# Kernel optimization log

Hardware: AMD Instinct MI355X
Metric: run time of the kernel (lower is better)

## Reference

```python
import jax, jax.numpy as jnp
from jax import lax
import numpy as np

D_MODEL = 1024
BATCH = 4
SEQ = 4096
DEPTH = 2
DEC_BATCH = 8
DEC_SEQ = 32

CHUNK = 64
D_A = D_MODEL
CONV_A_W = 3
D_B = D_MODEL
CONV_B_W = 4
LRU_BLOCKS = 8
LRU_BW = D_B // LRU_BLOCKS
LRU_C = 8.0
D_C = D_MODEL
C_HEADS = 8
C_HD = D_C // C_HEADS
PEER_HEADS = 8
PEER_DQ = 256
PEER_DH = PEER_DQ // 2
N_KEYS = 128
N_EXPERTS = N_KEYS * N_KEYS
PEER_TOPK = 16
PEER_BLOCK = 128
ALPHA = (2.0 * DEPTH) ** 0.25
BETA = (8.0 * DEPTH) ** -0.25
LN_EPS = 1e-5
RMS_EPS = 1e-6
IN_SPLITS = (D_A, D_A, D_A, D_B, D_B, D_C, D_C, D_C, D_C, D_MODEL, D_MODEL, D_MODEL)
IN_COLS = sum(IN_SPLITS)


def layer_norm(x, g, b):
    xf = x.astype(jnp.float32)
    mu = jnp.mean(xf, axis=-1, keepdims=True)
    var = jnp.mean(jnp.square(xf - mu), axis=-1, keepdims=True)
    return ((xf - mu) * lax.rsqrt(var + LN_EPS) * g + b).astype(x.dtype)


def causal_dwconv(u, past, w):
    width = w.shape[0]
    t_len = u.shape[1]
    full = jnp.concatenate([past.astype(u.dtype), u], axis=1)
    y = sum(full[:, k:k + t_len] * w[k] for k in range(width))
    return y, full[:, full.shape[1] - (width - 1):]


def rg_lru(x, w_a, b_a, w_x, b_x, lam, h0):
    bsz, t_len, _ = x.shape
    xf = x.astype(jnp.float32)
    xb = xf.reshape(bsz, t_len, LRU_BLOCKS, LRU_BW)
    r = jax.nn.sigmoid(jnp.einsum('btni,nij->btnj', xb, w_a).reshape(bsz, t_len, D_B) + b_a)
    gi = jax.nn.sigmoid(jnp.einsum('btni,nij->btnj', xb, w_x).reshape(bsz, t_len, D_B) + b_x)
    log_a = -LRU_C * r * jax.nn.softplus(-lam.astype(jnp.float32))
    a = jnp.exp(log_a)
    u = jnp.sqrt(-jnp.expm1(2.0 * log_a)) * (gi * xf)
    u = u.at[:, 0].add(a[:, 0] * h0.astype(jnp.float32))

    def combine(left, right):
        a1, b1 = left
        a2, b2 = right
        return a1 * a2, a2 * b1 + b2

    _, h = lax.associative_scan(combine, (a, u), axis=1)
    return h.astype(x.dtype), h[:, -1].astype(x.dtype)


def hgrn2_chunk(s0, blk):
    q, k, v, logf = blk
    l_len = q.shape[1]
    b = jnp.cumsum(logf, axis=1)
    mask = jnp.tril(jnp.ones((l_len, l_len), dtype=bool))
    diff = b[:, :, None] - b[:, None, :]
    decay = jnp.exp(jnp.where(mask[None, :, :, None, None], diff, -jnp.inf))
    att = jnp.einsum('bthd,bshd,btshd->bhts', q, k, decay)
    o = (jnp.einsum('bthd,bhde->bthe', q * jnp.exp(b), s0)
         + jnp.einsum('bhts,bshe->bthe', att, v))
    b_last = b[:, -1]
    s_new = (jnp.exp(b_last)[..., None] * s0
             + jnp.einsum('bshd,bshe->bhde', k * jnp.exp(b_last[:, None] - b), v))
    return s_new, o


def hgrn2(q, k, v, logf, s0):
    bsz, t_len, nh, _ = q.shape
    l_len = min(CHUNK, t_len)
    n_chunks = t_len // l_len

    def to_chunks(t):
        return t.reshape(bsz, n_chunks, l_len, nh, t.shape[-1]).swapaxes(0, 1)

    s_t, o = lax.scan(hgrn2_chunk, s0, (to_chunks(q), to_chunks(k), to_chunks(v), to_chunks(logf)))
    o = o.swapaxes(0, 1).reshape(bsz, t_len, nh, o.shape[-1])
    return o, s_t


def peer_block(xt, wq, keys, u_tab, v_tab):
    n = xt.shape[0]
    q = (xt @ wq).reshape(n, PEER_HEADS, 2, PEER_DH)
    s = jnp.einsum('nhpd,hpkd->nhpk', q, keys).astype(jnp.float32)
    sv, si = lax.top_k(s, PEER_TOPK)
    cand = (sv[:, :, 0, :, None] + sv[:, :, 1, None, :]).reshape(n, PEER_HEADS, PEER_TOPK * PEER_TOPK)
    cid = (si[:, :, 0, :, None] * N_KEYS + si[:, :, 1, None, :]).reshape(n, PEER_HEADS, PEER_TOPK * PEER_TOPK)
    top_s, top_p = lax.top_k(cand, PEER_TOPK)
    expert = jnp.take_along_axis(cid, top_p, axis=-1)
    g = jax.nn.softmax(top_s, axis=-1)
    h = jax.nn.gelu(jnp.einsum('nd,nhkd->nhk', xt, u_tab[expert]), approximate=False)
    return jnp.einsum('nhk,nhkd->nd', (g * h).astype(xt.dtype), v_tab[expert])


def peer(x, wq, keys, u_tab, v_tab):
    bsz, t_len, d = x.shape
    n = bsz * t_len
    blk = PEER_BLOCK if n % PEER_BLOCK == 0 else n
    xt = x.reshape(n // blk, blk, d)
    out = lax.map(lambda t: peer_block(t, wq, keys, u_tab, v_tab), xt)
    return out.reshape(bsz, t_len, d)


def trunk_layer(x, past_a, past_b, h0, s0, lb, w_in, b_in, conv_a_w, conv_b_w, conv_b_b,
                lru_wa, lru_ba, lru_wx, lru_bx, lru_lambda, hgrn_norm_g, w_out_a, w_out_b,
                w_out_c, w_o, ln1_g, ln1_b, peer_wq, peer_keys, peer_u, peer_v, ln2_g, ln2_b):
    bsz, t_len, _ = x.shape
    z = x @ w_in + b_in
    split_points = np.cumsum(IN_SPLITS)[:-1].tolist()
    a_b, a_c, a_x, b_x, b_g, c_q, c_f, c_i, c_g, g_a, g_b, g_c = jnp.split(z, split_points, axis=-1)

    conv_a, new_a = causal_dwconv(a_c * a_x, past_a, conv_a_w)
    y_a = (a_b * conv_a) @ w_out_a

    conv_b, new_b = causal_dwconv(b_x, past_b, conv_b_w)
    lru_out, h_t = rg_lru(conv_b + conv_b_b, lru_wa, lru_ba, lru_wx, lru_bx, lru_lambda, h0)
    y_b = (jax.nn.gelu(b_g, approximate=False) * lru_out) @ w_out_b

    def heads(t):
        return t.astype(jnp.float32).reshape(bsz, t_len, C_HEADS, C_HD)

    lb_h = lb.reshape(C_HEADS, C_HD)
    f = lb_h + (1.0 - lb_h) * jax.nn.sigmoid(heads(c_f))
    o, s_t = hgrn2(jax.nn.silu(heads(c_q)), 1.0 - f, heads(c_i), jnp.log(f), s0.astype(jnp.float32))
    o = o * lax.rsqrt(jnp.mean(jnp.square(o), axis=-1, keepdims=True) + RMS_EPS) * hgrn_norm_g
    o = o * jax.nn.silu(heads(c_g))
    y_c = o.reshape(bsz, t_len, D_C).astype(x.dtype) @ w_out_c

    merged = jax.nn.sigmoid(g_a) * y_a + jax.nn.sigmoid(g_b) * y_b + jax.nn.sigmoid(g_c) * y_c
    x = layer_norm(ALPHA * x + merged @ w_o, ln1_g, ln1_b)
    x = layer_norm(ALPHA * x + peer(x, peer_wq, peer_keys, peer_u, peer_v), ln2_g, ln2_b)
    return x, new_a, new_b, h_t, s_t.astype(x.dtype)


def setup_inputs(seed: int = 0) -> dict:
    key = jax.random.key(seed)
    ks = jax.random.split(key, 32)
    nrm = jax.random.normal
    f32 = jnp.float32
    a0 = jax.random.uniform(ks[15], (DEPTH, D_B), f32, 0.9, 0.999)
    a_root = a0 ** (1.0 / LRU_C)
    lru_lambda = jnp.log(a_root) - jnp.log1p(-a_root)
    return {
        'x_prompt': nrm(ks[0], (BATCH, SEQ, D_MODEL), f32),
        'x_sample': nrm(ks[1], (DEC_BATCH, DEC_SEQ, D_MODEL), f32),
        'state_conv_a': nrm(ks[2], (DEPTH, DEC_BATCH, CONV_A_W - 1, D_A), f32),
        'state_conv_b': nrm(ks[3], (DEPTH, DEC_BATCH, CONV_B_W - 1, D_B), f32),
        'state_lru': 0.5 * nrm(ks[4], (DEPTH, DEC_BATCH, D_B), f32),
        'state_hgrn': 0.5 * nrm(ks[5], (DEPTH, DEC_BATCH, C_HEADS, C_HD, C_HD), f32),
        'w_in': nrm(ks[6], (DEPTH, D_MODEL, IN_COLS), f32) * D_MODEL ** -0.5,
        'b_in': 0.02 * nrm(ks[7], (DEPTH, IN_COLS), f32),
        'conv_a_w': nrm(ks[8], (DEPTH, CONV_A_W, D_A), f32) * CONV_A_W ** -0.5,
        'conv_b_w': nrm(ks[9], (DEPTH, CONV_B_W, D_B), f32) * CONV_B_W ** -0.5,
        'conv_b_b': 0.02 * nrm(ks[10], (DEPTH, D_B), f32),
        'lru_wa': nrm(ks[11], (DEPTH, LRU_BLOCKS, LRU_BW, LRU_BW), f32) * LRU_BW ** -0.5,
        'lru_ba': 0.02 * nrm(ks[12], (DEPTH, D_B), f32),
        'lru_wx': nrm(ks[13], (DEPTH, LRU_BLOCKS, LRU_BW, LRU_BW), f32) * LRU_BW ** -0.5,
        'lru_bx': 0.02 * nrm(ks[14], (DEPTH, D_B), f32),
        'lru_lambda': lru_lambda,
        'hgrn_lb_logits': 0.5 * nrm(ks[16], (DEPTH, D_C), f32),
        'hgrn_norm_g': 1.0 + 0.05 * nrm(ks[17], (DEPTH, C_HD), f32),
        'w_out_a': nrm(ks[18], (DEPTH, D_A, D_MODEL), f32) * D_A ** -0.5,
        'w_out_b': nrm(ks[19], (DEPTH, D_B, D_MODEL), f32) * D_B ** -0.5,
        'w_out_c': nrm(ks[20], (DEPTH, D_C, D_MODEL), f32) * D_C ** -0.5,
        'w_o': nrm(ks[21], (DEPTH, D_MODEL, D_MODEL), f32) * (BETA * D_MODEL ** -0.5),
        'ln1_g': 1.0 + 0.05 * nrm(ks[22], (DEPTH, D_MODEL), f32),
        'ln1_b': 0.02 * nrm(ks[23], (DEPTH, D_MODEL), f32),
        'peer_wq': nrm(ks[24], (DEPTH, D_MODEL, PEER_HEADS * PEER_DQ), f32) * D_MODEL ** -0.5,
        'peer_keys': nrm(ks[25], (DEPTH, PEER_HEADS, 2, N_KEYS, PEER_DH), f32) * PEER_DH ** -0.5,
        'peer_u': nrm(ks[26], (DEPTH, N_EXPERTS, D_MODEL), f32) * D_MODEL ** -0.5,
        'peer_v': nrm(ks[27], (DEPTH, N_EXPERTS, D_MODEL), f32) * (BETA * PEER_HEADS ** -0.5),
        'ln2_g': 1.0 + 0.05 * nrm(ks[28], (DEPTH, D_MODEL), f32),
        'ln2_b': 0.02 * nrm(ks[29], (DEPTH, D_MODEL), f32),
    }


def reference(x_prompt, x_sample, state_conv_a, state_conv_b, state_lru, state_hgrn,
              w_in, b_in, conv_a_w, conv_b_w, conv_b_b, lru_wa, lru_ba, lru_wx, lru_bx,
              lru_lambda, hgrn_lb_logits, hgrn_norm_g, w_out_a, w_out_b, w_out_c, w_o,
              ln1_g, ln1_b, peer_wq, peer_keys, peer_u, peer_v, ln2_g, ln2_b):
    p = jax.nn.softmax(hgrn_lb_logits.astype(jnp.float32), axis=0)
    lbs = jnp.cumsum(p, axis=0) - p[0]
    xp, xs = x_prompt, x_sample
    bp = xp.shape[0]
    pa_l, pb_l, ph_l, ps_l = [], [], [], []
    sa_l, sb_l, sh_l, ss_l = [], [], [], []
    for l in range(DEPTH):
        lp = (w_in[l], b_in[l], conv_a_w[l], conv_b_w[l], conv_b_b[l], lru_wa[l], lru_ba[l],
              lru_wx[l], lru_bx[l], lru_lambda[l], hgrn_norm_g[l], w_out_a[l], w_out_b[l],
              w_out_c[l], w_o[l], ln1_g[l], ln1_b[l], peer_wq[l], peer_keys[l], peer_u[l],
              peer_v[l], ln2_g[l], ln2_b[l])
        xp, pa, pb, ph, ps = trunk_layer(
            xp,
            jnp.zeros((bp, CONV_A_W - 1, D_A), xp.dtype),
            jnp.zeros((bp, CONV_B_W - 1, D_B), xp.dtype),
            jnp.zeros((bp, D_B), xp.dtype),
            jnp.zeros((bp, C_HEADS, C_HD, C_HD), xp.dtype),
            lbs[l], *lp)
        xs, sa, sb, sh, ss = trunk_layer(
            xs, state_conv_a[l], state_conv_b[l], state_lru[l], state_hgrn[l], lbs[l], *lp)
        pa_l.append(pa); pb_l.append(pb); ph_l.append(ph); ps_l.append(ps)
        sa_l.append(sa); sb_l.append(sb); sh_l.append(sh); ss_l.append(ss)
    return (xp, xs,
            jnp.stack(pa_l), jnp.stack(pb_l), jnp.stack(ph_l), jnp.stack(ps_l),
            jnp.stack(sa_l), jnp.stack(sb_l), jnp.stack(sh_l), jnp.stack(ss_l))
```

## Files before the change

### kernel.hip

```cpp
#include <hip/hip_runtime.h>
#include <hip/hip_bf16.h>
#include <hip/hip_cooperative_groups.h>
#include <cstdio>
namespace cg = cooperative_groups;

typedef unsigned short bfu;
using bf16x8 = __attribute__((ext_vector_type(8))) short;
using f32x4 = __attribute__((ext_vector_type(4))) float;
#define DEVI __device__ __forceinline__

constexpr float ALPHA = 1.41421356237f;
constexpr int NCOL = 12288;

constexpr size_t O_WIN = 0;
constexpr size_t O_WOA = O_WIN + 25165824;
constexpr size_t O_WOB = O_WOA + 2097152;
constexpr size_t O_WOC = O_WOB + 2097152;
constexpr size_t O_WO = O_WOC + 2097152;
constexpr size_t O_WQ = O_WO + 2097152;
constexpr size_t O_KEYS = O_WQ + 4194304;
constexpr size_t O_LRU = O_KEYS + 524288;
constexpr size_t O_UTB = O_LRU + 524288;
constexpr size_t O_VTB = O_UTB + 33554432;
constexpr size_t O_LBS = O_VTB + 33554432;
// ... 14 lines not shown
constexpr size_t O_SC = O_QP + 34603008;

constexpr long OUT_YS = 16777216;
constexpr long OUT_CAP = 17039360;
constexpr long OUT_CBP = 17055744;
constexpr long OUT_LRP = 17080320;
constexpr long OUT_HGP = 17088512;
constexpr long OUT_CAS = 18137088;
constexpr long OUT_CBS = 18169856;
constexpr long OUT_LRS = 18219008;
constexpr long OUT_HGS = 18235392;

struct Params {
  const float* in[30];
  float* out;
  char* ws;
};

DEVI bfu f2b(float f) {
  unsigned u = __float_as_uint(f);
  u += 0x7FFFu + ((u >> 16) & 1u);
  return (bfu)(u >> 16);
}
DEVI float b2f(bfu b) { return __uint_as_float(((unsigned)b) << 16); }
DEVI float sigmoidf_(float x) { return 1.f / (1.f + __expf(-x)); }
DEVI float siluf_(float x) { return x / (1.f + __expf(-x)); }
DEVI float geluf_(float x) { return 0.5f * x * (1.f + erff(x * 0.70710678118f)); }
DEVI float wave_sum(float v) {
#pragma unroll
  for (int o = 32; o; o >>= 1) v += __shfl_xor(v, o);
  return v;
}

DEVI int ltid() { int t = threadIdx.x; asm volatile("" : "+v"(t)); return t; }
struct TokInfo { int sample, seq, t; };
DEVI TokInfo tokinfo(int it) {
  TokInfo r;
  if (it < 8192) { r.sample = 0; r.seq = it >> 12; r.t = it & 4095; }
  else if (it < 8448) { int q = it - 8192; r.sample = 1; r.seq = q >> 5; r.t = q & 31; }
  else { int q = it - 8448; r.sample = 0; r.seq = 2 + (q >> 12); r.t = q & 4095; }
  return r;
}
DEVI float* xrow(const Params& P, int it) {
  TokInfo ti = tokinfo(it);
  return ti.sample ? P.out + OUT_YS + (long)(ti.seq * 32 + ti.t) * 1024
                   : P.out + (long)(ti.seq * 4096 + ti.t) * 1024;
}

DEVI void stage_tile(const bfu* __restrict__ g, int ld, int k0, char* lds, int tid) {
#pragma unroll
  for (int i = 0; i < 4; ++i) {
    int b = tid * 16 + i * 4096;
    int r = b >> 7, cp = (b >> 4) & 7, gc = cp ^ (r & 7);
    __builtin_amdgcn_global_load_lds((const unsigned*)(g + (long)r * ld + k0 + gc * 8),
                                     (unsigned*)(lds + b), 16, 0, 0);
  }
}
DEVI bf16x8 ldfrag(const char* tile, int r, int kc) {
  return *reinterpret_cast<const bf16x8*>(tile + r * 128 + ((kc ^ (r & 7)) << 4));
}
DEVI void stage_tile_gate(const bfu* __restrict__ Wa, const bfu* __restrict__ Wx, int k0, char* lds, int tid) {
#pragma unroll
  for (int i = 0; i < 4; ++i) {
    int b = tid * 16 + i * 4096;
    int r = b >> 7, cp = (b >> 4) & 7, gc = cp ^ (r & 7);
    const bfu* base = (r & 32) ? Wx : Wa;
// ... 31 lines not shown
      for (int m = 0; m < 4; ++m)
#pragma unroll
        for (int n = 0; n < 4; ++n)
          acc[m][n] = __builtin_amdgcn_mfma_f32_16x16x32_bf16(af[m], bfr[n], acc[m][n], 0, 0, 0);
    }
  }
}
DEVI void gemm_core(f32x4 (&acc)[4][4], const bfu* __restrict__ A, int lda,
                    const bfu* __restrict__ B, int ldb, int K, char* smem, int tid) {
  gemm_core_t<0>(acc, A, lda, B, ldb, K, smem, tid);
}
DEVI void tile_rc(int id, int nM, int nN, int& pm, int& pn) {
  const int x = id & 7, q = id >> 3;
  const int gfull = nM >> 3;
  const int g = q / nN;
  if (g < gfull) {
    int r = q - g * nN;
    pn = (r >> 3) * 8 + x;
    pm = g * 8 + (r & 7);
  } else {
    int gsz = nM - gfull * 8;
    int r = q - gfull * nN;
    pn = (r / gsz) * 8 + x;
    pm = gfull * 8 + (r % gsz);
  }
}
#define ZERO_ACC(a) _Pragma("unroll") for (int m_ = 0; m_ < 4; ++m_) _Pragma("unroll") for (int n_ = 0; n_ < 4; ++n_) a[m_][n_] = f32x4{0.f, 0.f, 0.f, 0.f}
#define EPI_LOOP \
  const int wid_ = tid >> 6, lane_ = tid & 63; \
  const int wr_ = wid_ >> 1, wc_ = wid_ & 1, fr_ = lane_ & 15, fq_ = lane_ >> 4; \
  _Pragma("unroll") for (int m = 0; m < 4; ++m) for (int sb_ = (__builtin_amdgcn_sched_barrier(0), 0); sb_ < 1; ++sb_) _Pragma("unroll") for (int n = 0; n < 4; ++n) _Pragma("unroll") for (int j = 0; j < 4; ++j)
#define EPI_ROW (wr_ * 64 + m * 16 + fq_ * 4 + j)
#define EPI_COL (wc_ * 64 + n * 16 + fr_)

DEVI void transpose_tile(const float* __restrict__ src, bfu* __restrict__ dst, int R, int C, int r0, int c0, float* tile, int tid) {
  __syncthreads();
  {
    int tx = tid & 15, ty = tid >> 4;
#pragma unroll
    for (int i = 0; i < 4; ++i) {
      int r = ty + i * 16;
      float4 v = *reinterpret_cast<const float4*>(src + (long)(r0 + r) * C + c0 + tx * 4);
      float* tp = tile + r * 65 + tx * 4;
      tp[0] = v.x; tp[1] = v.y; tp[2] = v.z; tp[3] = v.w;
    }
  }
  __syncthreads();
  {
    int c = tid >> 2, rs = (tid & 3) * 16;
    unsigned pk[8];
#pragma unroll
    for (int i = 0; i < 8; ++i) {
      unsigned lo = f2b(tile[(rs + 2 * i) * 65 + c]);
      unsigned hi = f2b(tile[(rs + 2 * i + 1) * 65 + c]);
      pk[i] = lo | (hi << 16);
    }
    uint4* dp = reinterpret_cast<uint4*>(dst + (long)(c0 + c) * R + r0 + rs);
    dp[0] = make_uint4(pk[0], pk[1], pk[2], pk[3]);
    dp[1] = make_uint4(pk[4], pk[5], pk[6], pk[7]);
  }
}
DEVI void convert_chunk(const float* __restrict__ src, bfu* __restrict__ dst, int tid) {
  int o = tid * 8;
  float4 a = *reinterpret_cast<const float4*>(src + o);
  float4 b = *reinterpret_cast<const float4*>(src + o + 4);
  uint4 r;
// ... 59 lines not shown
      int q = id - X0;
      int c = (q & 3) * 256 + tid, ll = q >> 2;
      float a0 = P.in[16][c], a1 = P.in[16][1024 + c];
      float mx = fmaxf(a0, a1);
      float e0 = __expf(a0 - mx), e1 = __expf(a1 - mx);
      float p1 = e1 / (e0 + e1);
      float* lbs = (float*)(ws + O_LBS);
      lbs[ll * 1024 + c] = (ll == 0) ? 0.f : p1;
    }
  }
}

DEVI void phase_xcopy(const Params& P) {
  const int tid = ltid();
  bfu* xb = (bfu*)(P.ws + O_XB);
  for (int it = blockIdx.x; it < 16640; it += gridDim.x) {
    TokInfo ti = tokinfo(it);
    const float* src = ti.sample ? P.in[1] + (long)(ti.seq * 32 + ti.t) * 1024 : P.in[0] + (long)(ti.seq * 4096 + ti.t) * 1024;
    float* dst = xrow(P, it);
    int c = tid * 4;
    float4 v = *reinterpret_cast<const float4*>(src + c);
    *reinterpret_cast<float4*>(dst + c) = v;
    uint2 r;
    r.x = f2b(v.x) | ((unsigned)f2b(v.y) << 16);
    r.y = f2b(v.z) | ((unsigned)f2b(v.w) << 16);
    *reinterpret_cast<uint2*>(xb + (long)it * 1024 + c) = r;
  }
}

DEVI void phase_inproj(const Params& P, int l, int pass, char* smem) {
  const int tid = ltid();
  const int ntok = pass ? 8192 : 8448, base = pass ? 8448 : 0;
  const int nM = ntok / 128, nN = 96;
  const bfu* xb = (const bfu*)(P.ws + O_XB) + (long)base * 1024;
  const bfu* wT = (const bfu*)(P.ws + O_WIN);
  bfu* z = (bfu*)(P.ws + O_Z);
  const float* bin = P.in[7] + l * NCOL;
  for (int id = blockIdx.x; id < nM * nN; id += gridDim.x) {
    int pm, pn; tile_rc(id, nM, nN, pm, pn);
    f32x4 acc[4][4]; ZERO_ACC(acc);
    gemm_core(acc, xb + (long)pm * 128 * 1024, 1024, wT + (long)pn * 128 * 1024, 1024, 1024, smem, tid);
    EPI_LOOP {
      int row = pm * 128 + EPI_ROW, col = pn * 128 + EPI_COL;
      z[(long)row * NCOL + col] = f2b(acc[m][n][j] + bin[col]);
    }
  }
}

DEVI void load4bf(const bfu* p, float (&o)[4]) {
  uint2 v = *reinterpret_cast<const uint2*>(p);
  o[0] = __uint_as_float(v.x << 16); o[1] = __uint_as_float(v.x & 0xFFFF0000u);
  o[2] = __uint_as_float(v.y << 16); o[3] = __uint_as_float(v.y & 0xFFFF0000u);
}
DEVI void store4bf(bfu* p, const float (&v)[4]) {
  uint2 r;
  r.x = f2b(v[0]) | ((unsigned)f2b(v[1]) << 16);
  r.y = f2b(v[2]) | ((unsigned)f2b(v[3]) << 16);
  *reinterpret_cast<uint2*>(p) = r;
}
DEVI void ld4f(const float* p, float (&o)[4]) {
  float4 v = *reinterpret_cast<const float4*>(p);
  o[0] = v.x; o[1] = v.y; o[2] = v.z; o[3] = v.w;
}
DEVI void mixab_row4(const Params& P, int l, int base, int lt0, int tid) {
  const int it0 = base + lt0;
  const TokInfo ti = tokinfo(it0);
  const int T = ti.sample ? 32 : 4096;
  const int t0 = ti.t;
  const bfu* z = (const bfu*)(P.ws + O_Z);
  const int c = tid * 4;
  {
    float pk[6][4], ab[4][4], wa[3][4];
#pragma unroll
    for (int k = 0; k < 6; ++k) {
      const int tt = t0 - 2 + k;
      if (tt >= 0) {
        const bfu* zr = z + (long)(lt0 - 2 + k) * NCOL;
        float ac[4], ax[4];
// ... 52 lines not shown
      store4bf((bfu*)(P.ws + O_CB) + (long)(lt0 + r) * 1024 + c, o2);
    }
    if (t0 + 4 == T) {
      float* cbp = ti.sample ? P.out + OUT_CBS + (long)(l * 8 + ti.seq) * 3 * 1024 + c : P.out + OUT_CBP + (long)(l * 4 + ti.seq) * 3 * 1024 + c;
#pragma unroll
      for (int r = 0; r < 3; ++r)
        *reinterpret_cast<float4*>(cbp + r * 1024) = make_float4(xk[r + 4][0], xk[r + 4][1], xk[r + 4][2], xk[r + 4][3]);
    }
  }
}

struct ChunkInfo { int lt0, L, sample, seqi, c; };
DEVI ChunkInfo chunkinfo(int ck) {
  ChunkInfo r;
  if (ck < 128) { r.seqi = ck >> 6; r.c = ck & 63; r.lt0 = r.seqi * 4096 + r.c * 64; r.L = 64; r.sample = 0; }
  else { r.seqi = ck - 128; r.c = 0; r.lt0 = 8192 + r.seqi * 32; r.L = 32; r.sample = 1; }
  return r;
}

DEVI void h1_item(const Params& P, int l, int ck, int h, char* smem, int tid) {
  const ChunkInfo ci = chunkinfo(ck);
  const int lane = tid & 63, w = tid >> 6, fr = lane & 15, fq = lane >> 4;
  bfu* VT = (bfu*)smem;
  bfu* KT = VT + 128 * 72;
  bfu* FS = KT + 128 * 72;
  float* tots = (float*)(smem + 54272);
  float* decl = tots + 256;
  const int d = tid & 127, hf = tid >> 7, L = ci.L, Lh = L >> 1;
  const float lb = ((const float*)(P.ws + O_LBS))[l * 1024 + h * 128 + d];
  const bfu* Z = (const bfu*)(P.ws + O_Z);
  const bfu* zfb = Z + (long)ci.lt0 * NCOL + 6 * 1024 + h * 128;
  const bfu* zib = Z + (long)ci.lt0 * NCOL + 7 * 1024 + h * 128;
  __syncthreads();
  {
    uint4 vf[4], vi[4];
#pragma unroll
    for (int q = 0; q < 4; ++q) {
      const int idx = tid + 256 * q;
      const int sr = (idx & 15) | (((idx >> 8) & 3) << 4), c16 = ((idx >> 4) & 3) | (((idx >> 6) & 3) << 2);
      if (sr < L) {
        vf[q] = *reinterpret_cast<const uint4*>(zfb + (long)sr * NCOL + c16 * 8);
        vi[q] = *reinterpret_cast<const uint4*>(zib + (long)sr * NCOL + c16 * 8);
      } else { vf[q] = make_uint4(0, 0, 0, 0); vi[q] = make_uint4(0, 0, 0, 0); }
    }
#pragma unroll
    for (int q = 0; q < 4; ++q) {
      const int idx = tid + 256 * q;
      const int sr = (idx & 15) | (((idx >> 8) & 3) << 4), c16 = ((idx >> 4) & 3) | (((idx >> 6) & 3) << 2);
      *reinterpret_cast<uint4*>(FS + sr * 136 + c16 * 8) = vf[q];
      const unsigned vv[4] = {vi[q].x, vi[q].y, vi[q].z, vi[q].w};
#pragma unroll
      for (int i = 0; i < 4; ++i) {
        VT[(c16 * 8 + 2 * i) * 72 + sr] = (bfu)(vv[i] & 0xFFFFu);
        VT[(c16 * 8 + 2 * i + 1) * 72 + sr] = (bfu)(vv[i] >> 16);
      }
    }
  }
  __syncthreads();
  float tot = 0.f;
#pragma unroll 8
  for (int i = 0; i < Lh; ++i) {
    float f = lb + (1.f - lb) * sigmoidf_(b2f(FS[(hf * Lh + i) * 136 + d]));
    tot += __logf(f);
  }
  tots[hf * 128 + d] = tot;
  __syncthreads();
  float run = hf ? 0.f : tots[128 + d];
#pragma unroll 8
  for (int i = Lh - 1; i >= 0; --i) {
    const int sr = hf * Lh + i;
    float f = lb + (1.f - lb) * sigmoidf_(b2f(FS[sr * 136 + d]));
    KT[d * 72 + sr] = f2b((1.f - f) * __expf(run));
    run += __logf(f);
  }
  if (L == 32) {
    for (int sr = 32 + hf * 16; sr < 48 + hf * 16; ++sr) KT[d * 72 + sr] = 0;
  }
  if (hf == 0) {
    float dc = __expf(tots[d] + tots[128 + d]);
    decl[d] = dc;
    if (!ci.sample) ((float*)(P.ws + O_DEC))[((ci.seqi * 8 + h) * 64 + ci.c) * 128 + d] = dc;
  }
  __syncthreads();
// ... 40 lines not shown
        float4 r;
        r.x = dcl * s0.x + acc[mi][n][0]; r.y = dcl * s0.y + acc[mi][n][1];
        r.z = dcl * s0.z + acc[mi][n][2]; r.w = dcl * s0.w + acc[mi][n][3];
        *reinterpret_cast<float4*>(So + dd * 128 + e0) = r;
      }
  }
}

DEVI void phase2(const Params& P, int l, int pass, char* smem) {
  const int tid = ltid();
  const int ntok = pass ? 8192 : 8448, base = pass ? 8448 : 0;
  const int nck = pass ? 128 : 136;
  const int nH = nck * 8;
  const int total = nH + ntok / 4;
  for (int id = blockIdx.x; id < total; id += gridDim.x) {
    if (id < nH) h1_item(P, l, id >> 3, id & 7, smem, tid);
    else mixab_row4(P, l, base, (id - nH) * 4, tid);
  }
}

DEVI void gate_tile(const Params& P, int l, int pm, int q, char* smem, int tid) {
  const int nb = q >> 1, hb = q & 1;
  const bfu* cb = (const bfu*)(P.ws + O_CB);
  const bfu* A = cb + (long)pm * 128 * 1024 + nb * 128;
  const bfu* Wa = (const bfu*)(P.ws + O_LRU) + nb * 16384 + hb * 64 * 128;
  const bfu* Wx = Wa + 8 * 16384;
  float* au0 = (float*)(P.ws + O_AU);
  float* au1 = au0 + (long)8448 * 1024;
  const float* ba = P.in[12] + l * 1024;
  const float* bx = P.in[14] + l * 1024;
  const float* lam = P.in[15] + l * 1024;
  f32x4 acc[4][4]; ZERO_ACC(acc);
  gemm_core_t<1>(acc, A, 1024, Wa, 128, 128, smem, tid, Wx);
  const int wid = tid >> 6, lane = tid & 63, wr = wid >> 1, wc = wid & 1, fr = lane & 15, fq = lane >> 4;
#pragma unroll
  for (int n = 0; n < 2; ++n) {
    const int col = nb * 128 + hb * 64 + wc * 32 + n * 16 + fr;
    const float sp8 = -8.f * log1pf(__expf(-lam[col]));
    const float bav = ba[col], bxv = bx[col];
#pragma unroll
    for (int m = 0; m < 4; ++m) {
      __builtin_amdgcn_sched_barrier(0);
#pragma unroll
      for (int j = 0; j < 4; ++j) {
        const long row = pm * 128 + wr * 64 + m * 16 + fq * 4 + j;
        float r = sigmoidf_(acc[m][n][j] + bav);
        float gi = sigmoidf_(acc[m][n + 2][j] + bxv);
        float a = __expf(sp8 * r);
        float mult = sqrtf(fmaxf(1.f - a * a, 0.f));
        float xv = b2f(cb[row * 1024 + col]);
        au0[row * 1024 + col] = a;
        au1[row * 1024 + col] = mult * gi * xv;
      }
    }
  }
}
DEVI void h2_item(const Params& P, int l, int pass, int item, int tid) {
  const int sh = item >> 6, blk = item & 63;
  const int idx = blk * 256 + tid, e = idx >> 7, d = idx & 127;
  bfu* US = (bfu*)(P.ws + O_US) + ((long)sh * 64 << 14) + idx;
  const float* dec = (const float*)(P.ws + O_DEC) + (long)sh * 64 * 128 + d;
  float S = 0.f;
  for (int c0 = 0; c0 < 64; c0 += 8) {
    float u[8], dc[8];
#pragma unroll
    for (int i = 0; i < 8; ++i) { u[i] = b2f(US[(long)(c0 + i) << 14]); dc[i] = dec[(c0 + i) * 128]; }
#pragma unroll
    for (int i = 0; i < 8; ++i) { US[(long)(c0 + i) << 14] = f2b(S); S = dc[i] * S + u[i]; }
  }
  const int sl = sh >> 3, h = sh & 7, b = pass * 2 + sl;
  P.out[OUT_HGP + (((long)((l * 4 + b) * 8 + h)) << 14) + d * 128 + e] = S;
}
DEVI void phase3(const Params& P, int l, int pass, char* smem) {
  const int tid = ltid();
  const int ntok = pass ? 8192 : 8448;
  const int nG = (ntok / 128) * 16, nH2 = 1024;
  for (int id = blockIdx.x; id < nG + nH2; id += gridDim.x) {
    if (id < nG) gate_tile(P, l, id >> 4, id & 15, smem, tid);
    else h2_item(P, l, pass, id - nG, tid);
  }
}

DEVI void lsum_item(const Params& P, int tile, int cg4, int tid) {
  const int w = tid >> 6, lane = tid & 63;
  const int ch = (cg4 * 4 + w) * 64 + lane;
  const float* a0 = (const float*)(P.ws + O_AU) + (long)tile * 128 * 1024 + ch;
  const float* u0 = a0 + (long)8448 * 1024;
// ... 213 lines not shown
#pragma unroll 4
      for (int i = jf; i < tile; ++i) hcur = LS[(long)i * 2048 + ch] * hcur + LS[(long)i * 2048 + 1024 + ch];
    }
    for (int r0 = 0; r0 < 128; r0 += 8) {
      float av[8], uv[8], gv[8];
#pragma unroll
      for (int i = 0; i < 8; ++i) {
        long row = lt0 + r0 + i;
        av[i] = AU0[row * 1024 + ch]; uv[i] = AU1[row * 1024 + ch];
        gv[i] = b2f(Z[row * NCOL + 4 * 1024 + ch]);
      }
#pragma unroll
      for (int i = 0; i < 8; ++i) {
        int r = r0 + i;
        if (t0.sample && (r & 31) == 0) hcur = P.in[4][(long)(l * 8 + t0.seq + (r >> 5)) * 1024 + ch];
        hcur = av[i] * hcur + uv[i];
        UB[(long)(lt0 + r) * 1024 + ch] = f2b(geluf_(gv[i]) * hcur);
        if (t0.sample && (r & 31) == 31) P.out[OUT_LRS + (long)(l * 8 + t0.seq + (r >> 5)) * 1024 + ch] = hcur;
      }
    }
    if (!t0.sample && t0.t + 128 == 4096) P.out[OUT_LRP + (long)(l * 4 + t0.seq) * 1024 + ch] = hcur;
  }
}

template <int BR>
DEVI void p6_branch(const Params& P, int pm, int pn, float* macc, char* smem, int tid) {
  asm volatile("" : "+s"(pm), "+s"(pn));
  const bfu* Z = (const bfu*)(P.ws + O_Z);
  bfu* M = (bfu*)(P.ws + O_CB);
  const bfu* A = (const bfu*)(P.ws + (BR == 0 ? O_UA : BR == 1 ? O_UB : O_UC)) + (long)pm * 128 * 1024;
  const bfu* B = (const bfu*)(P.ws + (BR == 0 ? O_WOA : BR == 1 ? O_WOB : O_WOC)) + (long)pn * 128 * 1024;
  f32x4 acc[4][4]; ZERO_ACC(acc);
  gemm_core(acc, A, 1024, B, 1024, 1024, smem, tid);
  EPI_LOOP {
    int row = pm * 128 + EPI_ROW, col = pn * 128 + EPI_COL;
    float g = sigmoidf_(b2f(Z[(long)row * NCOL + (9 + BR) * 1024 + col]));
    float v = g * acc[m][n][j];
    if (BR > 0) v += macc[(long)row * 1024 + col];
    if (BR < 2) macc[(long)row * 1024 + col] = v;
    else M[(long)row * 1024 + col] = f2b(v);
  }
}
DEVI void phase6(const Params& P, int l, int pass, char* smem) {
  const int tid = ltid();
  const int ntok = pass ? 8192 : 8448;
  const int nM = ntok / 128, nN = 8;
  const bfu* Z = (const bfu*)(P.ws + O_Z);
  bfu* M = (bfu*)(P.ws + O_CB);
  for (int id = blockIdx.x; id < nM * nN; id += gridDim.x) {
    int pm = id >> 3, pn = id & 7;
    float* macc = (float*)(P.ws + O_AU);
    p6_branch<0>(P, pm, pn, macc, smem, tid);
    p6_branch<1>(P, pm, pn, macc, smem, tid);
    p6_branch<2>(P, pm, pn, macc, smem, tid);
  }
}

DEVI void phase7(const Params& P, int l, int pass, char* smem) {
  const int tid = ltid();
  const int ntok = pass ? 8192 : 8448, base = pass ? 8448 : 0;
  const int nM = ntok / 128, nN = 8;
  const bfu* M = (const bfu*)(P.ws + O_CB);
  const bfu* W = (const bfu*)(P.ws + O_WO);
  float* pre = (float*)(P.ws + O_PRE);
  for (int id = blockIdx.x; id < nM * nN; id += gridDim.x) {
    int pm = id >> 3, pn = id & 7;
    f32x4 acc[4][4]; ZERO_ACC(acc);
    gemm_core(acc, M + (long)pm * 128 * 1024, 1024, W + (long)pn * 128 * 1024, 1024, 1024, smem, tid);
    EPI_LOOP {
      int row = pm * 128 + EPI_ROW, col = pn * 128 + EPI_COL;
      const float* xr = xrow(P, base + row);
      pre[(long)row * 1024 + col] = ALPHA * xr[col] + acc[m][n][j];
    }
  }
}

DEVI void phase8(const Params& P, int l, int pass) {
  const int tid = ltid();
  const int ntok = pass ? 8192 : 8448, base = pass ? 8448 : 0;
  const int w = tid >> 6, lane = tid & 63;
  const float* pre = (const float*)(P.ws + O_PRE);
  const float* g = P.in[22] + l * 1024;
  const float* b = P.in[23] + l * 1024;
  bfu* xb = (bfu*)(P.ws + O_XB);
  for (int id = blockIdx.x; id < ntok / 4; id += gridDim.x) {
    int lt = id * 4 + w, it = base + lt;
    const float* src = pre + (long)lt * 1024;
    float v[16];
#pragma unroll
    for (int q = 0; q < 4; ++q) {
      float4 t = *reinterpret_cast<const float4*>(src + q * 256 + lane * 4);
      v[q * 4] = t.x; v[q * 4 + 1] = t.y; v[q * 4 + 2] = t.z; v[q * 4 + 3] = t.w;
    }
    float s = 0.f;
#pragma unroll
    for (int i = 0; i < 16; ++i) s += v[i];
    float mu = wave_sum(s) * (1.f / 1024.f);
    float ss = 0.f;
#pragma unroll
    for (int i = 0; i < 16; ++i) { float dlt = v[i] - mu; ss += dlt * dlt; }
    float rs = rsqrtf(wave_sum(ss) * (1.f / 1024.f) + 1e-5f);
    float* xr = xrow(P, it);
#pragma unroll
    for (int q = 0; q < 4; ++q) {
      int c = q * 256 + lane * 4;
      float o[4];
#pragma unroll
      for (int i = 0; i < 4; ++i) o[i] = (v[q * 4 + i] - mu) * rs * g[c + i] + b[c + i];
      *reinterpret_cast<float4*>(xr + c) = make_float4(o[0], o[1], o[2], o[3]);
      store4bf(xb + (long)it * 1024 + c, o);
    }
  }
}

DEVI void phase9(const Params& P, int l, int pass, char* smem) {
  const int tid = ltid();
  const int ntok = pass ? 8192 : 8448, base = pass ? 8448 : 0;
  const int nM = ntok / 128, nN = 16;
  const bfu* xb = (const bfu*)(P.ws + O_XB) + (long)base * 1024;
  const bfu* W = (const bfu*)(P.ws + O_WQ);
  bfu* qp = (bfu*)(P.ws + O_QP);
  for (int id = blockIdx.x; id < nM * nN; id += gridDim.x) {
    int pm, pn; tile_rc(id, nM, nN, pm, pn);
    f32x4 acc[4][4]; ZERO_ACC(acc);
    gemm_core(acc, xb + (long)pm * 128 * 1024, 1024, W + (long)pn * 128 * 1024, 1024, 1024, smem, tid);
    EPI_LOOP {
      int row = pm * 128 + EPI_ROW, col = pn * 128 + EPI_COL;
      qp[(long)row * 2048 + col] = f2b(acc[m][n][j]);
    }
  }
}
DEVI void phase10(const Params& P, int l, int pass, char* smem) {
  const int tid = ltid();
  const int ntok = pass ? 8192 : 8448;
  const int nM = ntok / 128, nN = 16;
  const bfu* qp = (const bfu*)(P.ws + O_QP);
  const bfu* KB = (const bfu*)(P.ws + O_KEYS);
  float* sc = (float*)(P.ws + O_SC);
  for (int id = blockIdx.x; id < nM * nN; id += gridDim.x) {
    int pm = id >> 4, pn = id & 15;
    f32x4 acc[4][4]; ZERO_ACC(acc);
    gemm_core(acc, qp + (long)pm * 128 * 2048 + pn * 128, 2048, KB + (long)pn * 16384, 128, 128, smem, tid);
    EPI_LOOP {
      int row = pm * 128 + EPI_ROW, col = pn * 128 + EPI_COL;
      sc[(long)row * 2048 + col] = acc[m][n][j];
    }
  }
}

constexpr int KLOW = 12;
__constant__ unsigned char CAND_IJ[50] = {
  0x00,0x01,0x02,0x03,0x04,0x05,0x06,0x07,0x08,0x09,0x0A,0x0B,0x0C,0x0D,0x0E,0x0F,
  0x10,0x11,0x12,0x13,0x14,0x15,0x16,0x17,
  0x20,0x21,0x22,0x23,0x24,
  0x30,0x31,0x32,0x33,
  0x40,0x41,0x42,
  0x50,0x51, 0x60,0x61, 0x70,0x71,
  0x80,0x90,0xA0,0xB0,0xC0,0xD0,0xE0,0xF0};
DEVI unsigned fkey(float f) {
  unsigned u = __float_as_uint(f);
  return (u & 0x80000000u) ? ~u : (u | 0x80000000u);
}
DEVI void dec16(uint4 v, f32x2 (&o)[8]) {
  o[0] = __builtin_amdgcn_cvt_pk_f32_fp8((int)v.x, false); o[1] = __builtin_amdgcn_cvt_pk_f32_fp8((int)v.x, true);
  o[2] = __builtin_amdgcn_cvt_pk_f32_fp8((int)v.y, false); o[3] = __builtin_amdgcn_cvt_pk_f32_fp8((int)v.y, true);
  o[4] = __builtin_amdgcn_cvt_pk_f32_fp8((int)v.z, false); o[5] = __builtin_amdgcn_cvt_pk_f32_fp8((int)v.z, true);
  o[6] = __builtin_amdgcn_cvt_pk_f32_fp8((int)v.w, false); o[7] = __builtin_amdgcn_cvt_pk_f32_fp8((int)v.w, true);
}
DEVI void phase11(const Params& P, int l, int pass, char* smem) {
  const int ntok = pass ? 8192 : 8448, base = pass ? 8448 : 0;
  const int tid = ltid(); const int w = tid >> 6, lane = tid & 63;
  float* scl = (float*)smem;
  float* sv = scl + 2048;
  int* si = (int*)(sv + 256);
  float* tops = (float*)(si + 256);
  int* tope = (int*)(tops + 128);
  float* wgt = (float*)(tope + 128);
  float* svs = wgt + 128;
// ... 335 lines not shown
```

Measured before the change: 5.330 ms.

## Stage GEMM epilogues through LDS for vectorized coalesced global stores

Several GEMM epilogues (input projection, branch output, w_o residual, PEER query and score GEMMs, RG-LRU gate epilogue) now write the accumulator tile to shared memory and then read it back row-major, so global loads and stores use 16-byte float4 or uint4 accesses instead of scattered scalar writes. Workspace pointer offsets are forced into scalar registers to reduce address arithmetic, and the HGRN chunk loader now loads in two halves to lower register pressure. The cost is extra LDS traffic and barriers per tile, plus LDS space that must not overlap live data.

Result: faster. 4.987 ms (-6.4%).

```diff
diff --git a/kernel.hip b/kernel.hip
--- a/kernel.hip
+++ b/kernel.hip
@@ -70,6 +70,7 @@
   return v;
 }
 
+DEVI char* wsp(const Params& P, size_t off) { asm volatile("" : "+s"(off)); return P.ws + off; }
 DEVI int ltid() { int t = threadIdx.x; asm volatile("" : "+v"(t)); return t; }
 struct TokInfo { int sample, seq, t; };
 DEVI TokInfo tokinfo(int it) {
@@ -167,6 +168,42 @@
   _Pragma("unroll") for (int m = 0; m < 4; ++m) for (int sb_ = (__builtin_amdgcn_sched_barrier(0), 0); sb_ < 1; ++sb_) _Pragma("unroll") for (int n = 0; n < 4; ++n) _Pragma("unroll") for (int j = 0; j < 4; ++j)
 #define EPI_ROW (wr_ * 64 + m * 16 + fq_ * 4 + j)
 #define EPI_COL (wc_ * 64 + n * 16 + fr_)
+
+DEVI void epi_stage_f32(const f32x4 (&acc)[4][4], char* smem, int tid) {
+  const int wid = tid >> 6, lane = tid & 63, wr = wid >> 1, wc = wid & 1, fr = lane & 15, fq = lane >> 4;
+  float* T = reinterpret_cast<float*>(smem);
+  __syncthreads();
+#pragma unroll
+  for (int m = 0; m < 4; ++m)
+#pragma unroll
+    for (int n = 0; n < 4; ++n)
+#pragma unroll
+      for (int j = 0; j < 4; ++j)
+        T[(wr * 64 + m * 16 + fq * 4 + j) * 128 + wc * 64 + n * 16 + fr] = acc[m][n][j];
+  __syncthreads();
+}
+DEVI void epi_store_bf16(const f32x4 (&acc)[4][4], const float* colbias, bfu* dst, long ld, char* smem, int tid) {
+  const int wid = tid >> 6, lane = tid & 63, wr = wid >> 1, wc = wid & 1, fr = lane & 15, fq = lane >> 4;
+  bfu* T = reinterpret_cast<bfu*>(smem);
+  __syncthreads();
+#pragma unroll
+  for (int n = 0; n < 4; ++n) {
+    const int col = wc * 64 + n * 16 + fr;
+    const float bias = colbias ? colbias[col] : 0.f;
+#pragma unroll
+    for (int m = 0; m < 4; ++m)
+#pragma unroll
+      for (int j = 0; j < 4; ++j)
+        T[(wr * 64 + m * 16 + fq * 4 + j) * 136 + col] = f2b(acc[m][n][j] + bias);
+  }
+  __syncthreads();
+#pragma unroll
+  for (int q = 0; q < 8; ++q) {
+    const int id = tid + 256 * q, row = id >> 4, c16 = id & 15;
+    uint4 v = *reinterpret_cast<const uint4*>(T + row * 136 + c16 * 8);
+    *reinterpret_cast<uint4*>(dst + (long)row * ld + c16 * 8) = v;
+  }
+}
 
 DEVI void transpose_tile(const float* __restrict__ src, bfu* __restrict__ dst, int R, int C, int r0, int c0, float* tile, int tid) {
   __syncthreads();
@@ -292,18 +329,15 @@
   const int tid = ltid();
   const int ntok = pass ? 8192 : 8448, base = pass ? 8448 : 0;
   const int nM = ntok / 128, nN = 96;
-  const bfu* xb = (const bfu*)(P.ws + O_XB) + (long)base * 1024;
-  const bfu* wT = (const bfu*)(P.ws + O_WIN);
-  bfu* z = (bfu*)(P.ws + O_Z);
+  const bfu* xb = (const bfu*)wsp(P, O_XB) + (long)base * 1024;
+  const bfu* wT = (const bfu*)wsp(P, O_WIN);
+  bfu* z = (bfu*)wsp(P, O_Z);
   const float* bin = P.in[7] + l * NCOL;
   for (int id = blockIdx.x; id < nM * nN; id += gridDim.x) {
     int pm, pn; tile_rc(id, nM, nN, pm, pn);
     f32x4 acc[4][4]; ZERO_ACC(acc);
     gemm_core(acc, xb + (long)pm * 128 * 1024, 1024, wT + (long)pn * 128 * 1024, 1024, 1024, smem, tid);
-    EPI_LOOP {
-      int row = pm * 128 + EPI_ROW, col = pn * 128 + EPI_COL;
-      z[(long)row * NCOL + col] = f2b(acc[m][n][j] + bin[col]);
-    }
+    epi_store_bf16(acc, bin + pn * 128, z + (long)pm * 128 * NCOL + pn * 128, NCOL, smem, tid);
   }
 }
 
@@ -422,23 +456,24 @@
   const bfu* zfb = Z + (long)ci.lt0 * NCOL + 6 * 1024 + h * 128;
   const bfu* zib = Z + (long)ci.lt0 * NCOL + 7 * 1024 + h * 128;
   __syncthreads();
-  {
-    uint4 vf[4], vi[4];
-#pragma unroll
-    for (int q = 0; q < 4; ++q) {
-      const int idx = tid + 256 * q;
+#pragma unroll 1
+  for (int q0 = 0; q0 < 4; q0 += 2) {
+    uint4 vf[2], vi[2];
+#pragma unroll
+    for (int qq = 0; qq < 2; ++qq) {
+      const int idx = tid + 256 * (q0 + qq);
       const int sr = (idx & 15) | (((idx >> 8) & 3) << 4), c16 = ((idx >> 4) & 3) | (((idx >> 6) & 3) << 2);
       if (sr < L) {
-        vf[q] = *reinterpret_cast<const uint4*>(zfb + (long)sr * NCOL + c16 * 8);
-        vi[q] = *reinterpret_cast<const uint4*>(zib + (long)sr * NCOL + c16 * 8);
-      } else { vf[q] = make_uint4(0, 0, 0, 0); vi[q] = make_uint4(0, 0, 0, 0); }
-    }
-#pragma unroll
-    for (int q = 0; q < 4; ++q) {
-      const int idx = tid + 256 * q;
+        vf[qq] = *reinterpret_cast<const uint4*>(zfb + (long)sr * NCOL + c16 * 8);
+        vi[qq] = *reinterpret_cast<const uint4*>(zib + (long)sr * NCOL + c16 * 8);
+      } else { vf[qq] = make_uint4(0, 0, 0, 0); vi[qq] = make_uint4(0, 0, 0, 0); }
+    }
+#pragma unroll
+    for (int qq = 0; qq < 2; ++qq) {
+      const int idx = tid + 256 * (q0 + qq);
       const int sr = (idx & 15) | (((idx >> 8) & 3) << 4), c16 = ((idx >> 4) & 3) | (((idx >> 6) & 3) << 2);
-      *reinterpret_cast<uint4*>(FS + sr * 136 + c16 * 8) = vf[q];
-      const unsigned vv[4] = {vi[q].x, vi[q].y, vi[q].z, vi[q].w};
+      *reinterpret_cast<uint4*>(FS + sr * 136 + c16 * 8) = vf[qq];
+      const unsigned vv[4] = {vi[qq].x, vi[qq].y, vi[qq].z, vi[qq].w};
 #pragma unroll
       for (int i = 0; i < 4; ++i) {
         VT[(c16 * 8 + 2 * i) * 72 + sr] = (bfu)(vv[i] & 0xFFFFu);
@@ -545,27 +580,31 @@
   const float* lam = P.in[15] + l * 1024;
   f32x4 acc[4][4]; ZERO_ACC(acc);
   gemm_core_t<1>(acc, A, 1024, Wa, 128, 128, smem, tid, Wx);
-  const int wid = tid >> 6, lane = tid & 63, wr = wid >> 1, wc = wid & 1, fr = lane & 15, fq = lane >> 4;
-#pragma unroll
-  for (int n = 0; n < 2; ++n) {
-    const int col = nb * 128 + hb * 64 + wc * 32 + n * 16 + fr;
-    const float sp8 = -8.f * log1pf(__expf(-lam[col]));
-    const float bav = ba[col], bxv = bx[col];
-#pragma unroll
-    for (int m = 0; m < 4; ++m) {
-      __builtin_amdgcn_sched_barrier(0);
-#pragma unroll
-      for (int j = 0; j < 4; ++j) {
-        const long row = pm * 128 + wr * 64 + m * 16 + fq * 4 + j;
-        float r = sigmoidf_(acc[m][n][j] + bav);
-        float gi = sigmoidf_(acc[m][n + 2][j] + bxv);
-        float a = __expf(sp8 * r);
-        float mult = sqrtf(fmaxf(1.f - a * a, 0.f));
-        float xv = b2f(cb[row * 1024 + col]);
-        au0[row * 1024 + col] = a;
-        au1[row * 1024 + col] = mult * gi * xv;
-      }
-    }
+  epi_stage_f32(acc, smem, tid);
+  const float* T = reinterpret_cast<const float*>(smem);
+#pragma unroll 2
+  for (int q = 0; q < 8; ++q) {
+    const int id = tid + 256 * q, row = id >> 4, g4 = id & 15;
+    const int cl = g4 * 4, wcc = cl >> 5, c32 = cl & 31;
+    const long grow = (long)pm * 128 + row;
+    const int col = nb * 128 + hb * 64 + cl;
+    float4 rp = *reinterpret_cast<const float4*>(T + row * 128 + wcc * 64 + c32);
+    float4 gp = *reinterpret_cast<const float4*>(T + row * 128 + wcc * 64 + 32 + c32);
+    float xv[4], bav[4], bxv[4], lmv[4];
+    load4bf(cb + grow * 1024 + col, xv);
+    ld4f(ba + col, bav); ld4f(bx + col, bxv); ld4f(lam + col, lmv);
+    const float rpa[4] = {rp.x, rp.y, rp.z, rp.w}, gpa[4] = {gp.x, gp.y, gp.z, gp.w};
+    float av[4], uv[4];
+#pragma unroll
+    for (int i = 0; i < 4; ++i) {
+      float r = sigmoidf_(rpa[i] + bav[i]);
+      float gi = sigmoidf_(gpa[i] + bxv[i]);
+      float a = __expf(-8.f * log1pf(__expf(-lmv[i])) * r);
+      av[i] = a;
+      uv[i] = sqrtf(fmaxf(1.f - a * a, 0.f)) * gi * xv[i];
+    }
+    *reinterpret_cast<float4*>(au0 + grow * 1024 + col) = make_float4(av[0], av[1], av[2], av[3]);
+    *reinterpret_cast<float4*>(au1 + grow * 1024 + col) = make_float4(uv[0], uv[1], uv[2], uv[3]);
   }
 }
 DEVI void h2_item(const Params& P, int l, int pass, int item, int tid) {
@@ -845,13 +884,23 @@
   const bfu* B = (const bfu*)(P.ws + (BR == 0 ? O_WOA : BR == 1 ? O_WOB : O_WOC)) + (long)pn * 128 * 1024;
   f32x4 acc[4][4]; ZERO_ACC(acc);
   gemm_core(acc, A, 1024, B, 1024, 1024, smem, tid);
-  EPI_LOOP {
-    int row = pm * 128 + EPI_ROW, col = pn * 128 + EPI_COL;
-    float g = sigmoidf_(b2f(Z[(long)row * NCOL + (9 + BR) * 1024 + col]));
-    float v = g * acc[m][n][j];
-    if (BR > 0) v += macc[(long)row * 1024 + col];
-    if (BR < 2) macc[(long)row * 1024 + col] = v;
-    else M[(long)row * 1024 + col] = f2b(v);
+  epi_stage_f32(acc, smem, tid);
+  const float* T = reinterpret_cast<const float*>(smem);
+#pragma unroll 4
+  for (int q = 0; q < 16; ++q) {
+    const int id = tid + 256 * q, row = id >> 5, c4 = id & 31;
+    const long grow = (long)pm * 128 + row;
+    const int gcol = pn * 128 + c4 * 4;
+    float4 a = *reinterpret_cast<const float4*>(T + row * 128 + c4 * 4);
+    float g[4];
+    load4bf(Z + grow * NCOL + (9 + BR) * 1024 + gcol, g);
+    float v[4] = {sigmoidf_(g[0]) * a.x, sigmoidf_(g[1]) * a.y, sigmoidf_(g[2]) * a.z, sigmoidf_(g[3]) * a.w};
+    if (BR > 0) {
+      float4 mo = *reinterpret_cast<const float4*>(macc + grow * 1024 + gcol);
+      v[0] += mo.x; v[1] += mo.y; v[2] += mo.z; v[3] += mo.w;
+    }
+    if (BR < 2) *reinterpret_cast<float4*>(macc + grow * 1024 + gcol) = make_float4(v[0], v[1], v[2], v[3]);
+    else store4bf(M + grow * 1024 + gcol, v);
   }
 }
 DEVI void phase6(const Params& P, int l, int pass, char* smem) {
@@ -873,17 +922,25 @@
   const int tid = ltid();
   const int ntok = pass ? 8192 : 8448, base = pass ? 8448 : 0;
   const int nM = ntok / 128, nN = 8;
-  const bfu* M = (const bfu*)(P.ws + O_CB);
-  const bfu* W = (const bfu*)(P.ws + O_WO);
-  float* pre = (float*)(P.ws + O_PRE);
+  const bfu* M = (const bfu*)wsp(P, O_CB);
+  const bfu* W = (const bfu*)wsp(P, O_WO);
+  float* pre = (float*)wsp(P, O_PRE);
   for (int id = blockIdx.x; id < nM * nN; id += gridDim.x) {
     int pm = id >> 3, pn = id & 7;
     f32x4 acc[4][4]; ZERO_ACC(acc);
     gemm_core(acc, M + (long)pm * 128 * 1024, 1024, W + (long)pn * 128 * 1024, 1024, 1024, smem, tid);
-    EPI_LOOP {
-      int row = pm * 128 + EPI_ROW, col = pn * 128 + EPI_COL;
-      const float* xr = xrow(P, base + row);
-      pre[(long)row * 1024 + col] = ALPHA * xr[col] + acc[m][n][j];
+    epi_stage_f32(acc, smem, tid);
+    {
+      const float* T = reinterpret_cast<const float*>(smem);
+#pragma unroll 4
+      for (int q = 0; q < 16; ++q) {
+        const int id = tid + 256 * q, row = id >> 5, c4 = id & 31;
+        const int grow = pm * 128 + row, gcol = pn * 128 + c4 * 4;
+        float4 a = *reinterpret_cast<const float4*>(T + row * 128 + c4 * 4);
+        float4 xx = *reinterpret_cast<const float4*>(xrow(P, base + grow) + gcol);
+        *reinterpret_cast<float4*>(pre + (long)grow * 1024 + gcol) =
+            make_float4(ALPHA * xx.x + a.x, ALPHA * xx.y + a.y, ALPHA * xx.z + a.z, ALPHA * xx.w + a.w);
+      }
     }
   }
 }
@@ -892,10 +949,10 @@
   const int tid = ltid();
   const int ntok = pass ? 8192 : 8448, base = pass ? 8448 : 0;
   const int w = tid >> 6, lane = tid & 63;
-  const float* pre = (const float*)(P.ws + O_PRE);
+  const float* pre = (const float*)wsp(P, O_PRE);
   const float* g = P.in[22] + l * 1024;
   const float* b = P.in[23] + l * 1024;
-  bfu* xb = (bfu*)(P.ws + O_XB);
+  bfu* xb = (bfu*)wsp(P, O_XB);
   for (int id = blockIdx.x; id < ntok / 4; id += gridDim.x) {
     int lt = id * 4 + w, it = base + lt;
     const float* src = pre + (long)lt * 1024;
@@ -930,33 +987,36 @@
   const int tid = ltid();
   const int ntok = pass ? 8192 : 8448, base = pass ? 8448 : 0;
   const int nM = ntok / 128, nN = 16;
-  const bfu* xb = (const bfu*)(P.ws + O_XB) + (long)base * 1024;
-  const bfu* W = (const bfu*)(P.ws + O_WQ);
-  bfu* qp = (bfu*)(P.ws + O_QP);
+  const bfu* xb = (const bfu*)wsp(P, O_XB) + (long)base * 1024;
+  const bfu* W = (const bfu*)wsp(P, O_WQ);
+  bfu* qp = (bfu*)wsp(P, O_QP);
   for (int id = blockIdx.x; id < nM * nN; id += gridDim.x) {
     int pm, pn; tile_rc(id, nM, nN, pm, pn);
     f32x4 acc[4][4]; ZERO_ACC(acc);
     gemm_core(acc, xb + (long)pm * 128 * 1024, 1024, W + (long)pn * 128 * 1024, 1024, 1024, smem, tid);
-    EPI_LOOP {
-      int row = pm * 128 + EPI_ROW, col = pn * 128 + EPI_COL;
-      qp[(long)row * 2048 + col] = f2b(acc[m][n][j]);
-    }
+    epi_store_bf16(acc, nullptr, qp + (long)pm * 128 * 2048 + pn * 128, 2048, smem, tid);
   }
 }
 DEVI void phase10(const Params& P, int l, int pass, char* smem) {
   const int tid = ltid();
   const int ntok = pass ? 8192 : 8448;
   const int nM = ntok / 128, nN = 16;
-  const bfu* qp = (const bfu*)(P.ws + O_QP);
-  const bfu* KB = (const bfu*)(P.ws + O_KEYS);
-  float* sc = (float*)(P.ws + O_SC);
+  const bfu* qp = (const bfu*)wsp(P, O_QP);
+  const bfu* KB = (const bfu*)wsp(P, O_KEYS);
+  float* sc = (float*)wsp(P, O_SC);
   for (int id = blockIdx.x; id < nM * nN; id += gridDim.x) {
     int pm = id >> 4, pn = id & 15;
     f32x4 acc[4][4]; ZERO_ACC(acc);
     gemm_core(acc, qp + (long)pm * 128 * 2048 + pn * 128, 2048, KB + (long)pn * 16384, 128, 128, smem, tid);
-    EPI_LOOP {
-      int row = pm * 128 + EPI_ROW, col = pn * 128 + EPI_COL;
-      sc[(long)row * 2048 + col] = acc[m][n][j];
+    epi_stage_f32(acc, smem, tid);
+    {
+      const float* T = reinterpret_cast<const float*>(smem);
+#pragma unroll 4
+      for (int q = 0; q < 16; ++q) {
+        const int id = tid + 256 * q, row = id >> 5, c4 = id & 31;
+        *reinterpret_cast<float4*>(sc + (long)(pm * 128 + row) * 2048 + pn * 128 + c4 * 4) =
+            *reinterpret_cast<const float4*>(T + row * 128 + c4 * 4);
+      }
     }
   }
 }
```
